# Kernel tuning notes

Hardware: AMD Instinct MI355X
Metric: run time of the kernel (lower is better)

The kernel has to match this reference:

```python
import jax
import jax.numpy as jnp
from jax import lax
import numpy as np

D_MODEL = 1024
BATCH = 16
SEQ = 2048
DEPTH = 2

CTX_LEN = 256
GRID_W = 64
HEAD_DIM = 64

NA_HEADS = 6
NA_WIN_ROWS = 8
NA_WIN_COLS = 16

GLA_HEADS = 4
GLA_DK = 32
GLA_DV = 64
GLA_RANK = 16
GLA_GATE_NORM = 16.0
GLA_CHUNK = 64

GQA_Q_HEADS = 6
GQA_KV_HEADS = 2
GQA_REP = GQA_Q_HEADS // GQA_KV_HEADS
Q_BLOCK = 128
ROPE_THETA = 10000.0
ROPE_AXIS_PAIRS = HEAD_DIM // 4

FFN_HIDDEN = ((8 * D_MODEL + 3 * 256 - 1) // (3 * 256)) * 256

NA_W = NA_HEADS * HEAD_DIM
GLA_KW = GLA_HEADS * GLA_DK
GLA_VW = GLA_HEADS * GLA_DV
GQA_QW = GQA_Q_HEADS * HEAD_DIM
GQA_KVW = GQA_KV_HEADS * HEAD_DIM
MIX_W = NA_W + GLA_VW + GQA_QW
IN_WIDTHS = (NA_W, NA_W, NA_W, GLA_KW, GLA_KW, GLA_VW, GLA_VW, 2 * GLA_RANK, GQA_QW, GQA_KVW, GQA_KVW)
IN_COLS = sum(IN_WIDTHS)
IN_SPLITS = [int(s) for s in np.cumsum(IN_WIDTHS)[:-1]]

DEEPNORM_ALPHA = (2.0 * DEPTH) ** 0.25
DEEPNORM_BETA = (8.0 * DEPTH) ** -0.25
LN_EPS = 1e-5
RMS_EPS = 1e-6


def layer_norm(x, g, b):
    xf = x.astype(jnp.float32)
    mu = jnp.mean(xf, axis=-1, keepdims=True)
    var = jnp.mean(jnp.square(xf - mu), axis=-1, keepdims=True)
    return ((xf - mu) * lax.rsqrt(var + LN_EPS) * g + b).astype(x.dtype)


def rms_norm(x, w):
    xf = x.astype(jnp.float32)
    ms = jnp.mean(jnp.square(xf), axis=-1, keepdims=True)
    return (xf * lax.rsqrt(ms + RMS_EPS) * w).astype(x.dtype)


def modulate(x, shift, scale):
    return x * (1 + scale) + shift


def to_heads(t, n_heads):
    b, n, _ = t.shape
    return t.reshape(b, n, n_heads, -1).transpose(0, 2, 1, 3)


def merge_heads(t):
    b, h, n, d = t.shape
    return t.transpose(0, 2, 1, 3).reshape(b, n, h * d)


def flip_seq(t):
    return jnp.flip(t, axis=2)


def axial_rope_tables(n_tokens):
    t = jnp.arange(n_tokens)
    row = (t // GRID_W).astype(jnp.float32)
    col = (t % GRID_W).astype(jnp.float32)
    inv_freq = ROPE_THETA ** (-jnp.arange(ROPE_AXIS_PAIRS, dtype=jnp.float32) / ROPE_AXIS_PAIRS)
    ang_r = row[:, None] * inv_freq
    ang_c = col[:, None] * inv_freq
    ang = jnp.concatenate([ang_r, ang_r, ang_c, ang_c], axis=-1)
    return jnp.cos(ang), jnp.sin(ang)


def apply_axial_rope(x, cos, sin):
    xf = x.astype(jnp.float32)
    x1, x2, x3, x4 = jnp.split(xf, 4, axis=-1)
    rot = jnp.concatenate([-x2, x1, -x4, x3], axis=-1)
    return (xf * cos + rot * sin).astype(x.dtype)


def context_attention(q, k, v):
    s = jnp.einsum('bgrqd,bgkd->bgrqk', q, k, preferred_element_type=jnp.float32) * (q.shape[-1] ** -0.5)
    p = jax.nn.softmax(s, axis=-1).astype(v.dtype)
    return jnp.einsum('bgrqk,bgkd->bgrqd', p, v)


def neighborhood_attention(q, k, v, k_ctx, v_ctx, rpb):
    B, H, N, d = q.shape
    rows = N // GRID_W
    wr = min(NA_WIN_ROWS, rows)
    scale = d ** -0.5
    qg = q.reshape(B, H, rows, GRID_W, d)
    kg = k.reshape(B, H, rows, GRID_W, d)
    vg = v.reshape(B, H, rows, GRID_W, d)
    cols = jnp.arange(GRID_W)
    col_start = jnp.clip(cols - NA_WIN_COLS // 2, 0, GRID_W - NA_WIN_COLS)
    col_in = (cols[None, :] >= col_start[:, None]) & (cols[None, :] < col_start[:, None] + NA_WIN_COLS)
    dc_idx = jnp.clip(cols[None, :] - cols[:, None], -(NA_WIN_COLS - 1), NA_WIN_COLS - 1) + (NA_WIN_COLS - 1)

    def row_block(r):
        rs = jnp.clip(r - wr // 2, 0, rows - wr)
        q_r = lax.dynamic_index_in_dim(qg, r, axis=2, keepdims=False)
        k_s = lax.dynamic_slice_in_dim(kg, rs, wr, axis=2)
        v_s = lax.dynamic_slice_in_dim(vg, rs, wr, axis=2)
        dr_idx = rs + jnp.arange(wr) - r + (NA_WIN_ROWS - 1)
        bias = rpb[:, dr_idx[None, :, None], dc_idx[:, None, :]]
        s_lat = jnp.einsum('bhqd,bhrkd->bhqrk', q_r, k_s, preferred_element_type=jnp.float32) * scale + bias.astype(jnp.float32)
        s_lat = jnp.where(col_in[:, None, :], s_lat, -jnp.inf).reshape(B, H, GRID_W, wr * GRID_W)
        s_ctx = jnp.einsum('bhqd,bhcd->bhqc', q_r, k_ctx, preferred_element_type=jnp.float32) * scale
        p = jax.nn.softmax(jnp.concatenate([s_lat, s_ctx], axis=-1), axis=-1).astype(v.dtype)
        p_lat = p[..., : wr * GRID_W].reshape(B, H, GRID_W, wr, GRID_W)
        p_ctx = p[..., wr * GRID_W:]
        return jnp.einsum('bhqrk,bhrkd->bhqd', p_lat, v_s) + jnp.einsum('bhqc,bhcd->bhqd', p_ctx, v_ctx)

    o = lax.map(row_block, jnp.arange(rows))
    return o.transpose(1, 2, 0, 3, 4).reshape(B, H, N, d)


def gqa_latent_attention(q, k, v, k_ctx, v_ctx):
    B, G, R, N, d = q.shape
    nb = N // Q_BLOCK
    keys = jnp.concatenate([k, k_ctx], axis=2)
    vals = jnp.concatenate([v, v_ctx], axis=2)
    qb = q.reshape(B, G, R, nb, Q_BLOCK, d).transpose(3, 0, 1, 2, 4, 5)

    def block(q_blk):
        s = jnp.einsum('bgrqd,bgkd->bgrqk', q_blk, keys, preferred_element_type=jnp.float32) * (d ** -0.5)
        p = jax.nn.softmax(s, axis=-1).astype(vals.dtype)
        return jnp.einsum('bgrqk,bgkd->bgrqd', p, vals)

    o = lax.map(block, qb)
    return o.transpose(1, 2, 3, 0, 4, 5).reshape(B, G * R, N, d)


def gla_log_gates(lr, wa2, ba):
    B, N, _ = lr.shape
    z = jnp.einsum('bner,erk->ebnk', lr.reshape(B, N, 2, GLA_RANK), wa2) + ba[:, None, None, :]
    la = jax.nn.log_sigmoid(z.astype(jnp.float32)) / GLA_GATE_NORM
    la = la.reshape(2, B, N, GLA_HEADS, GLA_DK).transpose(0, 1, 3, 2, 4)
    return la[0], la[1]


def gla_chunked(q, k, v, log_a, s0):
    B, H, N, dk = q.shape
    dv = v.shape[-1]
    nc = N // GLA_CHUNK

    def to_chunks(t):
        return t.astype(jnp.float32).reshape(B, H, nc, GLA_CHUNK, t.shape[-1]).transpose(2, 0, 1, 3, 4)

    causal = jnp.tril(jnp.ones((GLA_CHUNK, GLA_CHUNK), dtype=bool))

    def step(S, xs):
        qi, ki, vi, gi = xs
        b = jnp.cumsum(gi, axis=-2)
        b_last = b[..., -1:, :]
        diff = b[..., :, None, :] - b[..., None, :, :]
        decay = jnp.exp(jnp.where(causal[:, :, None], diff, -jnp.inf))
        A = jnp.einsum('bhtd,bhsd,bhtsd->bhts', qi, ki, decay)
        o = jnp.einsum('bhts,bhsv->bhtv', A, vi) + jnp.einsum('bhtd,bhdv->bhtv', qi * jnp.exp(b), S)
        S = jnp.exp(b_last)[..., 0, :, None] * S + jnp.einsum('bhsd,bhsv->bhdv', ki * jnp.exp(b_last - b), vi)
        return S, o

    S, o = lax.scan(step, s0.astype(jnp.float32), (to_chunks(q), to_chunks(k), to_chunks(v), to_chunks(log_a)))
    return o.transpose(1, 2, 0, 3, 4).reshape(B, H, N, dv).astype(v.dtype), S


def gla_final_state(k, v, log_a):
    b = jnp.cumsum(log_a.astype(jnp.float32), axis=2)
    w = jnp.exp(b[:, :, -1:, :] - b)
    return jnp.einsum('bhsd,bhsv->bhdv', k.astype(jnp.float32) * w, v.astype(jnp.float32))


def gla_bidirectional(q, k, v, la_f, la_b, s_f, s_b):
    o_f, s_f_end = gla_chunked(q, k, v, la_f, s_f)
    o_b, s_b_end = gla_chunked(flip_seq(q), flip_seq(k), flip_seq(v), flip_seq(la_b), s_b)
    return o_f + flip_seq(o_b), s_f_end, s_b_end


def gla_output(o, norm_w, g):
    return merge_heads(rms_norm(o, norm_w)) * jax.nn.silu(g)


def token_mixers(u, uc, w_in, rpb, gla_wa2, gla_ba, gla_norm_w, q_norm_w, k_norm_w, rope_cos, rope_sin, ctx_out):
    B, N, _ = u.shape
    (na_q, na_k, na_v, gl_q, gl_k, gl_v, gl_g, gl_lr, ga_q, ga_k, ga_v) = jnp.split(u @ w_in, IN_SPLITS, axis=-1)
    (na_qc, na_kc, na_vc, gl_qc, gl_kc, gl_vc, gl_gc, gl_lrc, ga_qc, ga_kc, ga_vc) = jnp.split(uc @ w_in, IN_SPLITS, axis=-1)

    k_na_c = to_heads(na_kc, NA_HEADS)
    v_na_c = to_heads(na_vc, NA_HEADS)
    o_na = neighborhood_attention(to_heads(na_q, NA_HEADS), to_heads(na_k, NA_HEADS), to_heads(na_v, NA_HEADS), k_na_c, v_na_c, rpb)

    la_f, la_b = gla_log_gates(gl_lr, gla_wa2, gla_ba)
    la_fc, la_bc = gla_log_gates(gl_lrc, gla_wa2, gla_ba)
    k_gl_c = to_heads(gl_kc, GLA_HEADS)
    v_gl_c = to_heads(gl_vc, GLA_HEADS)
    if ctx_out:
        s0 = jnp.zeros((B, GLA_HEADS, GLA_DK, GLA_DV), jnp.float32)
        q_gl_c = to_heads(gl_qc, GLA_HEADS) * GLA_DK ** -0.5
        oc_gl, s_f, s_b = gla_bidirectional(q_gl_c, k_gl_c, v_gl_c, la_fc, la_bc, s0, s0)
    else:
        s_f = gla_final_state(k_gl_c, v_gl_c, la_fc)
        s_b = gla_final_state(flip_seq(k_gl_c), flip_seq(v_gl_c), flip_seq(la_bc))
    o_gl, _, _ = gla_bidirectional(to_heads(gl_q, GLA_HEADS) * GLA_DK ** -0.5, to_heads(gl_k, GLA_HEADS), to_heads(gl_v, GLA_HEADS), la_f, la_b, s_f, s_b)

    q_ga = apply_axial_rope(rms_norm(to_heads(ga_q, GQA_Q_HEADS), q_norm_w), rope_cos, rope_sin)
    k_ga = apply_axial_rope(rms_norm(to_heads(ga_k, GQA_KV_HEADS), k_norm_w), rope_cos, rope_sin)
    k_ga_c = rms_norm(to_heads(ga_kc, GQA_KV_HEADS), k_norm_w)
    v_ga_c = to_heads(ga_vc, GQA_KV_HEADS)
    o_ga = gqa_latent_attention(q_ga.reshape(B, GQA_KV_HEADS, GQA_REP, N, HEAD_DIM), k_ga, to_heads(ga_v, GQA_KV_HEADS), k_ga_c, v_ga_c)

    o = jnp.concatenate([merge_heads(o_na), gla_output(o_gl, gla_norm_w, gl_g), merge_heads(o_ga)], axis=-1)
    if not ctx_out:
        return o, None

    L = uc.shape[1]
    oc_na = context_attention(to_heads(na_qc, NA_HEADS)[:, :, None], k_na_c, v_na_c)[:, :, 0]
    q_ga_c = rms_norm(to_heads(ga_qc, GQA_Q_HEADS), q_norm_w).reshape(B, GQA_KV_HEADS, GQA_REP, L, HEAD_DIM)
    oc_ga = context_attention(q_ga_c, k_ga_c, v_ga_c).reshape(B, GQA_Q_HEADS, L, HEAD_DIM)
    oc = jnp.concatenate([merge_heads(oc_na), gla_output(oc_gl, gla_norm_w, gl_gc), merge_heads(oc_ga)], axis=-1)
    return o, oc


def swiglu(u, w_ffn_in, w_ffn_out):
    a, b = jnp.split(u @ w_ffn_in, 2, axis=-1)
    return (jax.nn.silu(a) * b) @ w_ffn_out


# ... rest of the reference not shown
```

## Files before the change

kernel.hip:

```cpp
#include <hip/hip_runtime.h>
#include <hip/hip_cooperative_groups.h>
#include <cstdio>
#include <cstdint>
namespace cg = cooperative_groups;

#ifndef PM
#define PM 0x1ff
#endif
#ifndef GV
#define GV 0
#endif
#ifndef DUP
#define DUP 0
#endif
#ifndef ONE_LAUNCH
#define ONE_LAUNCH 1
#endif

typedef unsigned short bf16_t;
typedef short bf16x8 __attribute__((ext_vector_type(8)));
typedef short s16x4 __attribute__((ext_vector_type(4)));
typedef float f32x4 __attribute__((ext_vector_type(4)));
typedef float f32x2 __attribute__((ext_vector_type(2)));
typedef unsigned u32x4 __attribute__((ext_vector_type(4)));
typedef unsigned u32x2 __attribute__((ext_vector_type(2)));
#define DI __device__ __forceinline__

constexpr int NB = 16, NSEQ = 2048, LC = 256, DM = 1024;
constexpr int NLAT = NB * NSEQ;
constexpr int NCTX = NB * LC;
constexpr int NROWS = NLAT + NCTX;
constexpr int PC = 2592;
constexpr int NPAD_IN = 2688;
constexpr int FH = 2816;
constexpr int C_NAQ = 0, C_NAK = 384, C_NAV = 768, C_GLQ = 1152, C_GLK = 1280, C_GLV = 1408, C_GLG = 1664,
              C_GAQ = 1920, C_GAK = 2304, C_GAV = 2432, C_GLR = 2560;
constexpr float ALPHA = 1.41421356237f;
constexpr float LOG2E = 1.44269504089f;
constexpr float QSCALE = 0.125f * LOG2E;

constexpr size_t al256(size_t x) { return (x + 255) & ~(size_t)255; }
constexpr size_t OFF_WTIN = 0;
constexpr size_t OFF_WTOUT = OFF_WTIN + al256((size_t)2 * NPAD_IN * 1024 * 2);
constexpr size_t OFF_WTFI = OFF_WTOUT + al256((size_t)2 * 1024 * 1024 * 2);
constexpr size_t OFF_WTFO = OFF_WTFI + al256((size_t)2 * 5632 * 1024 * 2);
constexpr size_t OFF_MOD = OFF_WTFO + al256((size_t)2 * 1024 * FH * 2);
constexpr size_t OFF_TAB = OFF_MOD + al256((size_t)2 * 17 * 6144 * 4);
constexpr size_t OFF_ROPE = OFF_TAB + al256((size_t)2 * 4 * 17 * 1024 * 4);
constexpr size_t OFF_ST1 = OFF_ROPE + al256((size_t)2 * 64 * 16 * 4);
constexpr size_t OFF_ST2 = OFF_ST1 + al256((size_t)NROWS * 16 * 4);
constexpr size_t OFF_LS = OFF_ST2 + al256((size_t)NROWS * 16 * 4);
constexpr size_t OFF_BL = OFF_LS + al256((size_t)NB * 4 * 2 * 36 * 2048 * 4);
constexpr size_t OFF_CTXY2 = OFF_BL + al256((size_t)NB * 4 * 2 * 36 * 32 * 4);
constexpr size_t OFF_UF = OFF_LS;
constexpr size_t OFF_Y1 = OFF_UF + al256((size_t)NROWS * 1024 * 2);
constexpr size_t OFF_P = OFF_Y1 + al256((size_t)NROWS * 1024 * 4);
constexpr size_t OFF_BAR = OFF_P + al256((size_t)NROWS * FH * 2);
constexpr size_t BAR_BYTES = 16384;
constexpr size_t WS_END = OFF_BAR + BAR_BYTES;

constexpr int SMEM_BYTES = 73728 + 6144;
constexpr int NPHASE = 20;

struct Params {
  const float *x, *c, *ctx, *c_ctx, *w_ada, *b_ada, *w_in, *na_rpb, *gla_wa2, *gla_ba, *gla_norm_w, *qnorm_w, *knorm_w,
      *w_out, *ln1_g, *ln1_b, *w_ffn_in, *w_ffn_out, *ln2_g, *ln2_b;
  float* out;
  char* ws;
  int ph_lo, ph_hi;
  int wave_id, pad_;
};

typedef __bf16 bf16x2_t __attribute__((ext_vector_type(2)));
DI unsigned pack2(float lo, float hi) {
  bf16x2_t v = {(__bf16)lo, (__bf16)hi};
  return __builtin_bit_cast(unsigned, v);
}
DI bf16_t f2bf(float f) { return (bf16_t)(pack2(f, 0.f) & 0xffffu); }
DI float bf2f(unsigned h) { return __uint_as_float(h << 16); }
DI float bflo(unsigned u) { return __uint_as_float(u << 16); }
DI float bfhi(unsigned u) { return __uint_as_float(u & 0xffff0000u); }
DI f32x4 mfma16(bf16x8 a, bf16x8 b, f32x4 c) { return __builtin_amdgcn_mfma_f32_16x16x32_bf16(a, b, c, 0, 0, 0); }
DI float siluf(float x) { return x / (1.f + __expf(-x)); }
DI int tidx(const Params& p) {
  int t = (p.wave_id << 6) | (int)__builtin_amdgcn_mbcnt_hi(~0u, __builtin_amdgcn_mbcnt_lo(~0u, 0u));
  asm volatile("" : "+v"(t));
  return t;
}
DI float shx(float v, int m) { return __shfl_xor(v, m, 64); }

DI int dest_row(int kind, int n) {
  if (kind == 0) return n < 1920 ? n : (n < 1952 ? n + 640 : n - 32);
  if (kind == 2) { int q = n / FH, hd = n - q * FH; return (hd >> 6) * 128 + ((hd >> 5) & 1) * 64 + q * 32 + (hd & 31); }
  return n;
}

DI void wt_tile(const Params& p, const float* __restrict__ src, int K, int N, int kt, int nt, bf16_t* __restrict__ dst, int dstStride, int kind, char* smem) {
  float* tile = (float*)smem;
  const int tid = tidx(p), k0 = kt * 64, n0 = nt * 64;
#pragma unroll 4
  for (int ii = 0; ii < 16; ++ii) {
    int i = (tid >> 6) + 4 * ii, j = tid & 63, n = n0 + j;
    tile[i * 65 + j] = (n < N) ? src[(size_t)(k0 + i) * N + n] : 0.f;
  }
  __syncthreads();
#pragma unroll 4
  for (int ii = 0; ii < 16; ++ii) {
    int jj = (tid >> 6) + 4 * ii, kk = tid & 63, n = n0 + jj;
    if (n < N) dst[((size_t)((k0 + kk) >> 5) * dstStride + dest_row(kind, n)) * 32 + ((k0 + kk) & 31)] = f2bf(tile[kk * 65 + jj]);
  }
}

DI void mod_item(const Params& p, int l, int cgi, char* smem) {
  float* sc = (float*)smem;
  float* red = sc + 17 * 256;
  const int tid = tidx(p), col = tid & 31, kg = tid >> 5, n = cgi * 32 + col;
  float acc[17];
#pragma unroll
  for (int r = 0; r < 17; ++r) acc[r] = 0.f;
  const float* w = p.w_ada + (size_t)l * 1024 * 6144 + n;
  for (int kc = 0; kc < 4; ++kc) {
    __syncthreads();
#pragma unroll
    for (int r = 0; r < 17; ++r) {
      float v = (r < 16) ? p.c[r * 1024 + kc * 256 + tid] : p.c_ctx[kc * 256 + tid];
      sc[r * 256 + tid] = siluf(v);
    }
    __syncthreads();
#pragma unroll 4
    for (int kk = 0; kk < 32; ++kk) {
      int kl = kg * 32 + kk;
      float wv = w[(size_t)(kc * 256 + kl) * 6144];
#pragma unroll
      for (int r = 0; r < 17; ++r) acc[r] += sc[r * 256 + kl] * wv;
    }
  }
#pragma unroll
  for (int r = 0; r < 17; ++r) red[(kg * 17 + r) * 32 + col] = acc[r];
  __syncthreads();
  float* MOD = (float*)(p.ws + OFF_MOD);
  for (int o = tid; o < 17 * 32; o += 256) {
    int r = o >> 5, cc = o & 31;
    float s = p.b_ada[l * 6144 + cgi * 32 + cc];
#pragma unroll
    for (int g = 0; g < 8; ++g) s += red[(g * 17 + r) * 32 + cc];
    MOD[((size_t)l * 17 + r) * 6144 + cgi * 32 + cc] = s;
  }
}

DI void phase_prepA(const Params& p, char* smem) {
  const int tid = tidx(p);
  for (int it = blockIdx.x; it < 6435; it += gridDim.x) {
    __syncthreads();
    if (it < 6048) {
      int l = it / 3024, r = it % 3024;
      if (r < 656) wt_tile(p, p.w_in + (size_t)l * 1024 * 2592, 1024, 2592, r / 41, r % 41, (bf16_t*)(p.ws + OFF_WTIN) + (size_t)l * NPAD_IN * 1024, NPAD_IN, 0, smem);
      else if (r < 912) { r -= 656; wt_tile(p, p.w_out + (size_t)l * 1024 * 1024, 1024, 1024, r / 16, r % 16, (bf16_t*)(p.ws + OFF_WTOUT) + (size_t)l * 1024 * 1024, 1024, 1, smem); }
      else if (r < 2320) { r -= 912; wt_tile(p, p.w_ffn_in + (size_t)l * 1024 * 5632, 1024, 5632, r / 88, r % 88, (bf16_t*)(p.ws + OFF_WTFI) + (size_t)l * 5632 * 1024, 5632, 2, smem); }
      else { r -= 2320; wt_tile(p, p.w_ffn_out + (size_t)l * FH * 1024, FH, 1024, r / 16, r % 16, (bf16_t*)(p.ws + OFF_WTFO) + (size_t)l * 1024 * FH, 1024, 1, smem); }
    } else if (it < 6050) {
      int l = it - 6048;
      for (int i = tid; i < 32 * 384; i += 256) {
        u32x4* d = (u32x4*)((bf16_t*)(p.ws + OFF_WTIN) + (size_t)l * NPAD_IN * 1024 + ((size_t)(i / 384) * NPAD_IN + 2592) * 32);
        d[i % 384] = (u32x4){0u, 0u, 0u, 0u};
      }
    } else if (it < 6434) {
      int r = it - 6050;
      mod_item(p, r / 192, r % 192, smem);
    } else {
      float* rc = (float*)(p.ws + OFF_ROPE);
      for (int i = tid; i < 1024; i += 256) {
        int pos = i >> 4, f = i & 15;
        float invf = powf(10000.f, -(float)f / 16.f);
        float ang = (float)pos * invf;
        rc[i] = cosf(ang);
        rc[1024 + i] = sinf(ang);
      }
    }
  }
}

DI void phase_prepB(const Params& p) {
  const float* MOD = (const float*)(p.ws + OFF_MOD);
  float* TAB = (float*)(p.ws + OFF_TAB);
  for (int i = blockIdx.x * 256 + tidx(p); i < 2 * 17 * 1024; i += gridDim.x * 256) {
    int k = i & 1023, b = (i >> 10) % 17, l = i / (17 * 1024);
    const float* m = MOD + ((size_t)l * 17 + b) * 6144;
    float sh1 = m[k], sc1 = m[1024 + k], sh2 = m[3072 + k], sc2 = m[4096 + k];
    float g0 = (l == 0) ? 1.f : p.ln2_g[k], b0 = (l == 0) ? 0.f : p.ln2_b[k];
    float* t = TAB + (size_t)l * 4 * 17 * 1024 + b * 1024 + k;
    t[0 * 17 * 1024] = g0 * (1.f + sc1);
    t[1 * 17 * 1024] = b0 * (1.f + sc1) + sh1;
    t[2 * 17 * 1024] = p.ln1_g[l * 1024 + k] * (1.f + sc2);
    t[3 * 17 * 1024] = p.ln1_b[l * 1024 + k] * (1.f + sc2) + sh2;
  }
}

DI void row_stats(const float* st, float& mu, float& rs) {
  const f32x4* s4 = (const f32x4*)st;
  f32x4 a = s4[0], b = s4[1], c = s4[2], d = s4[3];
  float S = a.x + a.z + b.x + b.z + c.x + c.z + d.x + d.z;
  float SS = a.y + a.w + b.y + b.w + c.y + c.w + d.y + d.w;
  mu = S * (1.f / 1024.f);
  float var = fmaxf(SS * (1.f / 1024.f) - mu * mu, 0.f);
  rs = rsqrtf(var + 1e-5f);
}

template <int MODE, int VAR = 0>
DI void gemm_tile(const Params& p, int l, int tm, int tn, char* smem) {
  constexpr int K = (MODE == 3) ? FH : 1024;
  constexpr int NK = K / 32;
  char* As = smem;
// ... 316 lines not shown
    for (int mt = 0; mt < 4; ++mt)
      if (mt >= mt_lo && mt <= mt_hi) {
        kf[mt][0] = *(const bf16x8*)(Kb + koff + mt * 2048 + kx0);
        kf[mt][1] = *(const bf16x8*)(Kb + koff + mt * 2048 + kx1);
      }
    bf16x8 pf[NH][2];
    f32x4 s[NH][4];
#pragma unroll
    for (int hh = 0; hh < NH; ++hh)
#pragma unroll
      for (int mt = 0; mt < 4; ++mt) {
        if (mt >= mt_lo && mt <= mt_hi) {
          s[hh][mt] = mfma16(kf[mt][0], qf[hh][0], (f32x4){0.f, 0.f, 0.f, 0.f});
          s[hh][mt] = mfma16(kf[mt][1], qf[hh][1], s[hh][mt]);
        } else s[hh][mt] = (f32x4){-1e30f, -1e30f, -1e30f, -1e30f};
      }
    if (msk) {
#pragma unroll
      for (int hh = 0; hh < NH; ++hh)
#pragma unroll
        for (int mt = 0; mt < 4; ++mt)
          if (mt >= mt_lo && mt <= mt_hi) {
#pragma unroll
            for (int j = 0; j < 4; ++j) {
              int kc = mt * 16 + fq * 4 + j;
              bool valid = (kc >= cs) && (kc < cs + 16);
              int bi = min(max(kc - qj, -15), 15);
              s[hh][mt][j] = valid ? s[hh][mt][j] + rpbs[(dr0 + kb) * 31 + bi + 15] : -1e30f;
            }
          }
    }
#pragma unroll
    for (int hh = 0; hh < NH; ++hh) {
      float mx = fmaxf(fmaxf(fmaxf(s[hh][0][0], s[hh][0][1]), fmaxf(s[hh][0][2], s[hh][0][3])), fmaxf(fmaxf(s[hh][1][0], s[hh][1][1]), fmaxf(s[hh][1][2], s[hh][1][3])));
      mx = fmaxf(mx, fmaxf(fmaxf(fmaxf(s[hh][2][0], s[hh][2][1]), fmaxf(s[hh][2][2], s[hh][2][3])), fmaxf(fmaxf(s[hh][3][0], s[hh][3][1]), fmaxf(s[hh][3][2], s[hh][3][3]))));
      mx = fmaxf(mx, shx(mx, 16)); mx = fmaxf(mx, shx(mx, 32));
      const float mnew = fmaxf(mrun[hh], mx);
      const float alpha = __builtin_amdgcn_exp2f(mrun[hh] - mnew);
      mrun[hh] = mnew;
      const f32x4 av = (f32x4){alpha, alpha, alpha, alpha}, mv = (f32x4){mnew, mnew, mnew, mnew};
      lsum[hh] = lsum[hh] * av;
#pragma unroll
      for (int i = 0; i < 4; ++i) o[hh][i] = o[hh][i] * av;
#pragma unroll
      for (int mt = 0; mt < 4; ++mt) {
        f32x4 d = s[hh][mt] - mv;
        d[0] = __builtin_amdgcn_exp2f(d[0]); d[1] = __builtin_amdgcn_exp2f(d[1]); d[2] = __builtin_amdgcn_exp2f(d[2]); d[3] = __builtin_amdgcn_exp2f(d[3]);
        s[hh][mt] = d;
      }
#pragma unroll
      for (int kp = 0; kp < 2; ++kp) {
        u32x4 pk;
        pk.x = pack2(s[hh][2 * kp][0], s[hh][2 * kp][1]); pk.y = pack2(s[hh][2 * kp][2], s[hh][2 * kp][3]);
        pk.z = pack2(s[hh][2 * kp + 1][0], s[hh][2 * kp + 1][1]); pk.w = pack2(s[hh][2 * kp + 1][2], s[hh][2 * kp + 1][3]);
        pf[hh][kp] = __builtin_bit_cast(bf16x8, pk);
      }
    }
#pragma unroll
    for (int kp = 0; kp < 2; ++kp) {
      if ((kp == 0 && mt_lo <= 1) || (kp == 1 && mt_hi >= 2)) {
#pragma unroll
        for (int hh = 0; hh < NH; ++hh) lsum[hh] = mfma16(ones, pf[hh][kp], lsum[hh]);
        s16x4 vl[4], vh[4];
        {
          const unsigned a0 = (unsigned)(size_t)(Vb + voff + kp * 4096 + (((0 + ((fr & 3) >> 1)) ^ vr7) * 16));
          const unsigned a1 = (unsigned)(size_t)(Vb + voff + kp * 4096 + (((2 + ((fr & 3) >> 1)) ^ vr7) * 16));
          const unsigned a2 = (unsigned)(size_t)(Vb + voff + kp * 4096 + (((4 + ((fr & 3) >> 1)) ^ vr7) * 16));
          const unsigned a3 = (unsigned)(size_t)(Vb + voff + kp * 4096 + (((6 + ((fr & 3) >> 1)) ^ vr7) * 16));
          asm volatile(
              "ds_read_b64_tr_b16 %0, %8\n\tds_read_b64_tr_b16 %1, %8 offset:2048\n\t"
              "ds_read_b64_tr_b16 %2, %9\n\tds_read_b64_tr_b16 %3, %9 offset:2048\n\t"
              "ds_read_b64_tr_b16 %4, %10\n\tds_read_b64_tr_b16 %5, %10 offset:2048\n\t"
              "ds_read_b64_tr_b16 %6, %11\n\tds_read_b64_tr_b16 %7, %11 offset:2048\n\t"
              "s_waitcnt lgkmcnt(0)"
              : "=&v"(vl[0]), "=&v"(vh[0]), "=&v"(vl[1]), "=&v"(vh[1]), "=&v"(vl[2]), "=&v"(vh[2]), "=&v"(vl[3]), "=&v"(vh[3])
              : "v"(a0), "v"(a1), "v"(a2), "v"(a3)
              : "memory");
        }
#pragma unroll
        for (int dt = 0; dt < 4; ++dt) {
          bf16x8 vf = __builtin_shufflevector(vl[dt], vh[dt], 0, 1, 2, 3, 4, 5, 6, 7);
#pragma unroll
          for (int hh = 0; hh < NH; ++hh) o[hh][dt] = mfma16(vf, pf[hh][kp], o[hh][dt]);
        }
      }
    }
    if (kb + 2 < nb) asm volatile("s_waitcnt vmcnt(4) lgkmcnt(0)" ::: "memory");
    else asm volatile("s_waitcnt vmcnt(0) lgkmcnt(0)" ::: "memory");
    __builtin_amdgcn_s_barrier();
    asm volatile("" ::: "memory");
    sc = (sc == 2) ? 0 : sc + 1;
  }
#pragma unroll
  for (int hh = 0; hh < NH; ++hh) {
    const float inv = 1.f / lsum[hh][0];
    bf16_t* op = dry ? (bf16_t*)(p.ws + OFF_Y1) + (size_t)((qrow0 + w * 16 + fr) & 16383) * PC + qcol + hh * 64 + fq * 4
                     : P + (size_t)(qrow0 + w * 16 + fr) * PC + qcol + hh * 64 + fq * 4;
#pragma unroll
    for (int dt = 0; dt < 4; ++dt) {
      u32x2 u; u.x = pack2(o[hh][dt][0] * inv, o[hh][dt][1] * inv); u.y = pack2(o[hh][dt][2] * inv, o[hh][dt][3] * inv);
      *(u32x2*)(op + dt * 16) = u;
    }
  }
}

DI float logsig(float z) { return fminf(z, 0.f) - __logf(1.f + __expf(-fabsf(z))); }
DI int chunk_row0(int b, int cidx) { return cidx < 4 ? NLAT + b * LC + cidx * 64 : b * NSEQ + (cidx - 4) * 64; }
DI int chain_pos(int cidx, int dir) { return dir == 0 ? cidx : (cidx < 4 ? 3 - cidx : 39 - cidx); }

DI void gla_gates(const Params& p, int l, int h, int dir, int row0, float* bs, float* lrs, float* was, float* segt) {
  const int tid = tidx(p);
  const bf16_t* P = (const bf16_t*)(p.ws + OFF_P);
  {
    int s = tid >> 2, r4 = (tid & 3) * 4;
    u32x2 u = *(const u32x2*)(P + (size_t)(row0 + s) * PC + C_GLR + dir * 16 + r4);
    lrs[s * 17 + r4] = bflo(u.x); lrs[s * 17 + r4 + 1] = bfhi(u.x); lrs[s * 17 + r4 + 2] = bflo(u.y); lrs[s * 17 + r4 + 3] = bfhi(u.y);
    for (int i = tid; i < 512; i += 256) was[i] = p.gla_wa2[(((size_t)l * 2 + dir) * 16 + (i >> 5)) * 128 + h * 32 + (i & 31)];
  }
  __syncthreads();
  const int d = tid & 31, sg = tid >> 5;
  const float ba = p.gla_ba[(l * 2 + dir) * 128 + h * 32 + d];
  float la[8];
#pragma unroll
  for (int i = 0; i < 8; ++i) {
    int s = sg * 8 + i;
    float z = ba;
#pragma unroll
    for (int r = 0; r < 16; ++r) z += lrs[s * 17 + r] * was[r * 32 + d];
    la[i] = logsig(z) * (1.f / 16.f);
  }
  if (dir == 0) {
#pragma unroll
    for (int i = 1; i < 8; ++i) la[i] += la[i - 1];
    segt[sg * 32 + d] = la[7];
  } else {
#pragma unroll
    for (int i = 6; i >= 0; --i) la[i] += la[i + 1];
    segt[sg * 32 + d] = la[0];
  }
  __syncthreads();
  float pre = 0.f;
#pragma unroll
  for (int g = 0; g < 8; ++g) {
    float v = segt[g * 32 + d];
    if (dir == 0 ? (g < sg) : (g > sg)) pre += v;
  }
#pragma unroll
  for (int i = 0; i < 8; ++i) bs[(sg * 8 + i) * 33 + d] = la[i] + pre;
  __syncthreads();
}

DI void gla_passA(const Params& p, int l, int item, char* smem) {
  float* bs = (float*)smem;
  float* kw = bs + 64 * 33;
  float* vs = kw + 64 * 32;
  float* lrs = vs + 64 * 64;
  float* was = lrs + 64 * 17;
  float* segt = was + 512;
  const int tid = tidx(p);
  int dir = item & 1, cidx = (item >> 1) % 36, bh = item / 72, h = bh & 3, b = bh >> 2;
  const int row0 = chunk_row0(b, cidx);
  const bf16_t* P = (const bf16_t*)(p.ws + OFF_P);
  __syncthreads();
  gla_gates(p, l, h, dir, row0, bs, lrs, was, segt);
  {
    int s = tid >> 2, d8 = (tid & 3) * 8;
    u32x4 u = *(const u32x4*)(P + (size_t)(row0 + s) * PC + C_GLK + h * 32 + d8);
    unsigned uu[4] = {u.x, u.y, u.z, u.w};
    const int slast = dir == 0 ? 63 : 0;
#pragma unroll
    for (int e = 0; e < 4; ++e) {
      int d0 = d8 + 2 * e;
      kw[s * 32 + d0] = bflo(uu[e]) * __expf(bs[slast * 33 + d0] - bs[s * 33 + d0]);
      kw[s * 32 + d0 + 1] = bfhi(uu[e]) * __expf(bs[slast * 33 + d0 + 1] - bs[s * 33 + d0 + 1]);
    }
    int v16 = (tid & 3) * 16;
#pragma unroll
    for (int q = 0; q < 2; ++q) {
      u32x4 w = *(const u32x4*)(P + (size_t)(row0 + s) * PC + C_GLV + h * 64 + v16 + q * 8);
      unsigned ww[4] = {w.x, w.y, w.z, w.w};
#pragma unroll
      for (int e = 0; e < 4; ++e) { vs[s * 64 + v16 + q * 8 + 2 * e] = bflo(ww[e]); vs[s * 64 + v16 + q * 8 + 2 * e + 1] = bfhi(ww[e]); }
    }
  }
  __syncthreads();
  const int v = tid & 63, dg = (tid >> 6) * 8;
  float acc[8];
#pragma unroll
  for (int i = 0; i < 8; ++i) acc[i] = 0.f;
  for (int s = 0; s < 64; ++s) {
    float vv = vs[s * 64 + v];
    f32x4 k0 = *(const f32x4*)(kw + s * 32 + dg), k1 = *(const f32x4*)(kw + s * 32 + dg + 4);
    acc[0] += k0.x * vv; acc[1] += k0.y * vv; acc[2] += k0.z * vv; acc[3] += k0.w * vv;
    acc[4] += k1.x * vv; acc[5] += k1.y * vv; acc[6] += k1.z * vv; acc[7] += k1.w * vv;
  }
  const int pos = chain_pos(cidx, dir);
  float* LS = (float*)(p.ws + OFF_LS) + ((size_t)((b * 4 + h) * 2 + dir) * 36 + pos) * 2048;
#pragma unroll
  for (int i = 0; i < 8; ++i) LS[(dg + i) * 64 + v] = acc[i];
  if (tid < 32) {
    float* BL = (float*)(p.ws + OFF_BL) + ((size_t)((b * 4 + h) * 2 + dir) * 36 + pos) * 32;
    BL[tid] = bs[(dir == 0 ? 63 : 0) * 33 + tid];
  }
}

DI void gla_scan(const Params& p, int item) {
  const int tid = tidx(p);
  const int chain = item >> 3, e = (item & 7) * 256 + tid, d = e >> 6;
  float* LS = (float*)(p.ws + OFF_LS) + (size_t)chain * 36 * 2048 + e;
  const float* BL = (const float*)(p.ws + OFF_BL) + (size_t)chain * 36 * 32 + d;
  float S = 0.f;
#pragma unroll 6
  for (int pos = 0; pos < 36; ++pos) {
    float x = LS[(size_t)pos * 2048], bl = BL[pos * 32];
    LS[(size_t)pos * 2048] = S;
    S = __expf(bl) * S + x;
  }
}

DI void gla_passB(const Params& p, int l, int b, int h, int cidx, char* smem, bool dry = false) {
  float* bs = (float*)smem;
  bf16_t* Qe = (bf16_t*)(bs + 64 * 33);
  bf16_t* Ke = Qe + 64 * 40;
  bf16_t* Vs = Ke + 64 * 40;
  bf16_t* S0 = Vs + 64 * 72;
  float* lrs = (float*)(S0 + 32 * 72);
  float* was = lrs + 64 * 17;
  float* segt = was + 512;
  const int tid = tidx(p), lane = tid & 63, w = tid >> 6, fr = lane & 15, fq = lane >> 4;
  const int row0 = chunk_row0(b, cidx);
  bf16_t* P = (bf16_t*)(p.ws + OFF_P);
  f32x4 o[4];
#pragma unroll
  for (int i = 0; i < 4; ++i) o[i] = (f32x4){0.f, 0.f, 0.f, 0.f};
  __syncthreads();
  {
    int s = tid >> 2, v16 = (tid & 3) * 16;
    const bf16_t* vp = P + (size_t)(row0 + s) * PC + C_GLV + h * 64 + v16;
    *(u32x4*)(Vs + s * 72 + v16) = *(const u32x4*)vp;
    *(u32x4*)(Vs + s * 72 + v16 + 8) = *(const u32x4*)(vp + 8);
  }
  for (int dir = 0; dir < 2; ++dir) {
    gla_gates(p, l, h, dir, row0, bs, lrs, was, segt);
    {
      int s = tid >> 2, d8 = (tid & 3) * 8;
      u32x4 uq = *(const u32x4*)(P + (size_t)(row0 + s) * PC + C_GLQ + h * 32 + d8);
      u32x4 uk = *(const u32x4*)(P + (size_t)(row0 + s) * PC + C_GLK + h * 32 + d8);
      u32x4 oq, ok;
#pragma unroll
      for (int e = 0; e < 4; ++e) {
        int d0 = d8 + 2 * e;
        float b0 = bs[s * 33 + d0], b1 = bs[s * 33 + d0 + 1];
        oq[e] = pack2(bflo(uq[e]) * __expf(b0), bfhi(uq[e]) * __expf(b1));
        ok[e] = pack2(bflo(uk[e]) * __expf(-b0), bfhi(uk[e]) * __expf(-b1));
      }
      *(u32x4*)(Qe + s * 40 + d8) = oq;
      *(u32x4*)(Ke + s * 40 + d8) = ok;
      const int pos = chain_pos(cidx, dir);
      const float* LS = (const float*)(p.ws + OFF_LS) + ((size_t)((b * 4 + h) * 2 + dir) * 36 + pos) * 2048;
      int d = tid >> 3, v8 = (tid & 7) * 8;
      f32x4 s0 = *(const f32x4*)(LS + d * 64 + v8), s1 = *(const f32x4*)(LS + d * 64 + v8 + 4);
      u32x4 os;
      os.x = pack2(s0.x, s0.y); os.y = pack2(s0.z, s0.w); os.z = pack2(s1.x, s1.y); os.w = pack2(s1.z, s1.w);
      *(u32x4*)(S0 + d * 72 + v8) = os;
    }
    __syncthreads();
    {
      const bf16x8 qf = *(const bf16x8*)(Qe + (w * 16 + fr) * 40 + fq * 8);
      f32x4 at[4];
#pragma unroll
      for (int mt = 0; mt < 4; ++mt) {
        const bool need = dir == 0 ? (mt <= w) : (mt >= w);
        if (need) {
          const bf16x8 kf = *(const bf16x8*)(Ke + (mt * 16 + fr) * 40 + fq * 8);
          at[mt] = mfma16(kf, qf, (f32x4){0.f, 0.f, 0.f, 0.f});
          if (mt == w) {
#pragma unroll
            for (int j = 0; j < 4; ++j) {
              const int sI = fq * 4 + j;
              const bool keep = dir == 0 ? (sI <= fr) : (sI >= fr);
              at[mt][j] = keep ? at[mt][j] : 0.f;
            }
          }
        } else at[mt] = (f32x4){0.f, 0.f, 0.f, 0.f};
      }
#pragma unroll
      for (int kp = 0; kp < 2; ++kp) {
        const bool needp = dir == 0 ? (2 * kp <= w) : (2 * kp + 1 >= w);
        if (needp) {
          u32x4 pk;
          pk.x = pack2(at[2 * kp][0], at[2 * kp][1]); pk.y = pack2(at[2 * kp][2], at[2 * kp][3]);
          pk.z = pack2(at[2 * kp + 1][0], at[2 * kp + 1][1]); pk.w = pack2(at[2 * kp + 1][2], at[2 * kp + 1][3]);
          const bf16x8 pf = __builtin_bit_cast(bf16x8, pk);
#pragma unroll
          for (int dt = 0; dt < 4; ++dt) {
            const bf16_t* vp = Vs + (kp * 32 + fq * 4 + (fr >> 2)) * 72 + dt * 16 + (fr & 3) * 4;
            s16x4 lo = __builtin_amdgcn_ds_read_tr16_b64_v4i16((lds_s16x4*)vp);
            s16x4 hi = __builtin_amdgcn_ds_read_tr16_b64_v4i16((lds_s16x4*)(vp + 16 * 72));
            bf16x8 vf = __builtin_shufflevector(lo, hi, 0, 1, 2, 3, 4, 5, 6, 7);
            o[dt] = mfma16(vf, pf, o[dt]);
          }
        }
      }
#pragma unroll
      for (int dt = 0; dt < 4; ++dt) {
        const bf16_t* sp = S0 + (fq * 8 + (fr >> 2)) * 72 + dt * 16 + (fr & 3) * 4;
        s16x4 lo = __builtin_amdgcn_ds_read_tr16_b64_v4i16((lds_s16x4*)sp);
        s16x4 hi = __builtin_amdgcn_ds_read_tr16_b64_v4i16((lds_s16x4*)(sp + 4 * 72));
        bf16x8 sf = __builtin_shufflevector(lo, hi, 0, 1, 2, 3, 4, 5, 6, 7);
        o[dt] = mfma16(sf, qf, o[dt]);
      }
    }
    __syncthreads();
  }
  float ss = 0.f;
#pragma unroll
  for (int dt = 0; dt < 4; ++dt) ss += o[dt][0] * o[dt][0] + o[dt][1] * o[dt][1] + o[dt][2] * o[dt][2] + o[dt][3] * o[dt][3];
  ss += shx(ss, 16); ss += shx(ss, 32);
  const float inv = rsqrtf(ss * (1.f / 64.f) + 1e-6f);
#pragma unroll
  for (int dt = 0; dt < 4; ++dt) {
    const f32x4 nw = *(const f32x4*)(p.gla_norm_w + l * 64 + dt * 16 + fq * 4);
    bf16_t* gp = P + (size_t)(row0 + w * 16 + fr) * PC + C_GLG + h * 64 + dt * 16 + fq * 4;
    u32x2 g = *(const u32x2*)gp;
    u32x2 u;
    u.x = pack2(o[dt][0] * inv * nw.x * siluf(bflo(g.x)), o[dt][1] * inv * nw.y * siluf(bfhi(g.x)));
    u.y = pack2(o[dt][2] * inv * nw.z * siluf(bflo(g.y)), o[dt][3] * inv * nw.w * siluf(bfhi(g.y)));
    if (dry) gp = (bf16_t*)(p.ws + OFF_Y1) + (size_t)((row0 + w * 16 + fr) & 16383) * PC + C_GLG + h * 64 + dt * 16 + fq * 4;
    *(u32x2*)gp = u;
  }
}

DI void phase_mixA(const Params& p, int l, char* smem, bool dry = false, int only = 3) {
  const int NGQA = NB * 2 * 32, NGLA = NB * 4 * 36 * 2;
  for (int it = blockIdx.x; it < NGQA + NGLA; it += gridDim.x) {
    if (it < NGQA) {
      if (!(only & 1)) continue;
      int b = it >> 6, rem = it & 63, g = rem >> 5, qt = rem & 31;
      attn_item<3>(p, b * NSEQ + qt * 64, C_GAQ + g * 192, C_GAK + g * 64, C_GAV + g * 64, b * NSEQ, 32, NLAT + b * LC, 4, false, 0, nullptr, smem, dry);
    } else if (only & 2) gla_passA(p, l, it - NGQA, smem);
  }
}
DI void phase_mixS(const Params& p, int l, char* smem, bool dry = false) {
  const int NSC = NB * 4 * 2 * 8, NNA = NB * 6 * 32, NCG = (l == 0) ? NB * 2 * 4 : 0, NCN = (l == 0) ? NB * 6 * 4 : 0;
  for (int it = blockIdx.x; it < NSC + NNA + NCG + NCN; it += gridDim.x) {
    if (it < NSC) {
      if (!dry) gla_scan(p, it);
    } else if (it < NSC + NNA) {
      int i = it - NSC, b = i / 192, rem = i % 192, h = rem >> 5, r = rem & 31;
      int rs = min(max(r - 4, 0), 24);
      attn_item<1>(p, b * NSEQ + r * 64, C_NAQ + h * 64, C_NAK + h * 64, C_NAV + h * 64, b * NSEQ + rs * 64, 8, NLAT + b * LC, 4, true, rs - r + 7,
                   p.na_rpb + ((size_t)l * 6 + h) * 465, smem, dry);
    } else if (it < NSC + NNA + NCG) {
      int i = it - NSC - NNA, b = i >> 3, g = (i >> 2) & 1, qt = i & 3;
      attn_item<3>(p, NLAT + b * LC + qt * 64, C_GAQ + g * 192, C_GAK + g * 64, C_GAV + g * 64, 0, 0, NLAT + b * LC, 4, false, 0, nullptr, smem, dry);
    } else {
      int i = it - NSC - NNA - NCG, b = i / 24, rem = i % 24, h = rem >> 2, qt = rem & 3;
      attn_item<1>(p, NLAT + b * LC + qt * 64, C_NAQ + h * 64, C_NAK + h * 64, C_NAV + h * 64, 0, 0, NLAT + b * LC, 4, false, 0, nullptr, smem, dry);
    }
  }
}
DI void phase_mixB(const Params& p, int l, char* smem, bool dry = false) {
  const int cpl = (l == 0) ? 36 : 32;
  const int NGLB = NB * 4 * cpl;
  for (int it = blockIdx.x; it < NGLB; it += gridDim.x) {
    int cc = it % cpl, bh = it / cpl;
    gla_passB(p, l, bh >> 2, bh & 3, cc + (36 - cpl), smem, dry);
  }
}

DI void phase_final(const Params& p) {
  const int lane = tidx(p) & 63, w = tidx(p) >> 6;
  const float* g = p.ln2_g + 1024; const float* bb = p.ln2_b + 1024;
  for (int r = blockIdx.x * 4 + w; r < NLAT; r += gridDim.x * 4) {
    float* row = p.out + (size_t)r * 1024;
    f32x4 v[4];
    float s = 0.f;
#pragma unroll
    for (int i = 0; i < 4; ++i) { v[i] = *(const f32x4*)(row + i * 256 + lane * 4); s += v[i].x + v[i].y + v[i].z + v[i].w; }
#pragma unroll
    for (int m = 1; m < 64; m <<= 1) s += shx(s, m);
    float mu = s * (1.f / 1024.f), ss = 0.f;
#pragma unroll
    for (int i = 0; i < 4; ++i) { float a = v[i].x - mu, b = v[i].y - mu, c = v[i].z - mu, d = v[i].w - mu; ss += a * a + b * b + c * c + d * d; }
#pragma unroll
    for (int m = 1; m < 64; m <<= 1) ss += shx(ss, m);
    float rs = rsqrtf(ss * (1.f / 1024.f) + 1e-5f);
#pragma unroll
    for (int i = 0; i < 4; ++i) {
      f32x4 gg = *(const f32x4*)(g + i * 256 + lane * 4), be = *(const f32x4*)(bb + i * 256 + lane * 4), o;
      o.x = (v[i].x - mu) * rs * gg.x + be.x; o.y = (v[i].y - mu) * rs * gg.y + be.y;
      o.z = (v[i].z - mu) * rs * gg.z + be.z; o.w = (v[i].w - mu) * rs * gg.w + be.w;
      *(f32x4*)(row + i * 256 + lane * 4) = o;
    }
  }
}

DI void phase_uconv(const Params& p, int kind, int l) {
  const int tid = tidx(p), lane = tid & 63, w = tid >> 6;
  const int nrows = (kind == 1 && l == 1) ? NLAT : NROWS;
  const float* MODb = (const float*)(p.ws + OFF_MOD);
  const float* TABb = (const float*)(p.ws + OFF_TAB) + (size_t)l * 4 * 17 * 1024;
  for (int r = blockIdx.x * 4 + w; r < nrows; r += gridDim.x * 4) {
    const bool lat = r < NLAT;
    const int b = lat ? r / NSEQ : 16;
    const float* src; const float* st = nullptr; bf16_t* dstb;
    if (kind == 0) {
      if (l == 0) src = lat ? p.x + (size_t)r * 1024 : p.ctx + (size_t)(r - NLAT) * 1024;
      else { src = lat ? p.out + (size_t)r * 1024 : (const float*)(p.ws + OFF_CTXY2) + (size_t)(r - NLAT) * 1024; st = (const float*)(p.ws + OFF_ST2) + (size_t)r * 16; }
      dstb = (bf16_t*)(p.ws + OFF_Y1);
    } else {
      src = (const float*)(p.ws + OFF_Y1) + (size_t)r * 1024; st = (const float*)(p.ws + OFF_ST1) + (size_t)r * 16;
      dstb = (bf16_t*)(p.ws + OFF_UF);
    }
    float mu = 0.f, rs = 1.f;
    if (st) row_stats(st, mu, rs);
    const bool raw = (kind == 0 && l == 0);
    const float* t1 = raw ? MODb + (size_t)b * 6144 + 1024 : TABb + (size_t)(kind * 2) * 17 * 1024 + b * 1024;
    const float* t2 = raw ? MODb + (size_t)b * 6144 : TABb + (size_t)(kind * 2 + 1) * 17 * 1024 + b * 1024;
#pragma unroll
    for (int i = 0; i < 4; ++i) {
      const int k = i * 256 + lane * 4;
      f32x4 v = *(const f32x4*)(src + k), a = *(const f32x4*)(t1 + k), c = *(const f32x4*)(t2 + k);
      if (raw) { a.x += 1.f; a.y += 1.f; a.z += 1.f; a.w += 1.f; }
      u32x2 u;
      u.x = pack2((v.x - mu) * rs * a.x + c.x, (v.y - mu) * rs * a.y + c.y);
      u.y = pack2((v.z - mu) * rs * a.z + c.z, (v.w - mu) * rs * a.w + c.w);
      *(u32x2*)(dstb + ((size_t)(k >> 5) * NROWS + r) * 32 + (k & 31)) = u;
    }
  }
}

#define XB_TMO      128
#define XB_XCNT(j)  (256  + 64 * (j))
#define XB_XSUB(j)  (1280 + 64 * (j))
#define XB_XGEN(j)  (2304 + 64 * (j))
#define XB_TOP      3328
#define XB_TOPGEN   3392
#define XCD_BAR_WORDS 3456
#define XB_SPIN_CAP (1u << 18)
#define LAS __attribute__((address_space(3)))

__device__ __forceinline__ unsigned xb_ld(unsigned* p)              { return __hip_atomic_load(p, __ATOMIC_RELAXED, __HIP_MEMORY_SCOPE_AGENT); }
__device__ __forceinline__ unsigned xb_add(unsigned* p, unsigned v) { return __hip_atomic_fetch_add(p, v, __ATOMIC_RELAXED, __HIP_MEMORY_SCOPE_AGENT); }
__device__ __forceinline__ unsigned xb_xcc_id() { return (unsigned)__builtin_amdgcn_s_getreg((3 << 11) | 20) & 0xFu; }
#define XB_SPIN(cond, bar) do { unsigned _sp = 0; while (cond) { __builtin_amdgcn_s_sleep(1); \
    if ((++_sp & 255u) == 0u) { if (xb_ld(&(bar)[XB_TMO])) break; if (_sp > XB_SPIN_CAP) { atomicAdd(&(bar)[XB_TMO], 1u); break; } } } } while (0)

struct XcdBarrier {
    unsigned* bar; unsigned x;
    volatile LAS unsigned* st;
};

__device__ __forceinline__ XcdBarrier xcd_barrier_post(unsigned* bar, volatile LAS unsigned* st) {
    XcdBarrier b; b.bar = bar; b.x = xb_xcc_id(); b.st = st;
    if (threadIdx.x == 0) (void)xb_add(&bar[XB_XCNT(b.x)], 1u);
    return b;
}
__device__ __forceinline__ void xcd_barrier_complete(unsigned* bar, unsigned x, unsigned& nloc, unsigned& nx) {
    const unsigned G = gridDim.x * gridDim.y * gridDim.z;
    unsigned sum, cnt, mine, sp = 0u;
    for (;;) {
        sum = 0u; cnt = 0u; mine = 0u;
#pragma unroll
        for (unsigned j = 0; j < 16; ++j) { const unsigned c = xb_ld(&bar[XB_XCNT(j)]); sum += c; cnt += (c > 0u) ? 1u : 0u; mine = (j == x) ? c : mine; }
        if (sum == G) break;
        __builtin_amdgcn_s_sleep(1);
        if ((++sp & 255u) == 0u) { if (xb_ld(&bar[XB_TMO])) break; if (sp > XB_SPIN_CAP) { atomicAdd(&bar[XB_TMO], 1u); break; } }
    }
    nloc = mine > 0u ? mine : 1u; nx = cnt > 0u ? cnt : 1u;
}

__device__ __forceinline__ void xcd_barrier(const XcdBarrier& b) {
    asm volatile("s_waitcnt vmcnt(0)" ::: "memory");
    __syncthreads();
    if (threadIdx.x == 0) {
        unsigned* bar = b.bar;
        __builtin_amdgcn_s_waitcnt(0);
        unsigned nloc = b.st[0], nx = b.st[1];
        if (nloc == 0u) { xcd_barrier_complete(bar, b.x, nloc, nx); b.st[0] = nloc; b.st[1] = nx; }
        const unsigned old = xb_add(&bar[XB_XSUB(b.x)], 1u);
        const unsigned gen = old / nloc;
        if (old + 1u == (gen + 1u) * nloc) {
            __builtin_amdgcn_fence(__ATOMIC_RELEASE, "agent");
            asm volatile("s_waitcnt vmcnt(0)" ::: "memory");
            const unsigned og = xb_add(&bar[XB_TOP], 1u);
            const unsigned tg = og / nx;
// ... 82 lines not shown
```

Measured before the change: 3.757 ms.

## Merge GLA passA directions, use MFMA for chunk states, cache gate cumsums

```diff
diff --git a/kernel.hip b/kernel.hip
--- a/kernel.hip
+++ b/kernel.hip
@@ -57,7 +57,8 @@
 constexpr size_t OFF_P = OFF_Y1 + al256((size_t)NROWS * 1024 * 4);
 constexpr size_t OFF_BAR = OFF_P + al256((size_t)NROWS * FH * 2);
 constexpr size_t BAR_BYTES = 16384;
-constexpr size_t WS_END = OFF_BAR + BAR_BYTES;
+constexpr size_t OFF_BS = OFF_BAR + BAR_BYTES;
+constexpr size_t WS_END = OFF_BS + al256((size_t)NB * 4 * 2 * 36 * 2048 * 4);
 
 constexpr int SMEM_BYTES = 73728 + 6144;
 constexpr int NPHASE = 20;
@@ -680,55 +681,71 @@
 
 DI void gla_passA(const Params& p, int l, int item, char* smem) {
   float* bs = (float*)smem;
-  float* kw = bs + 64 * 33;
-  float* vs = kw + 64 * 32;
-  float* lrs = vs + 64 * 64;
+  bf16_t* Kw = (bf16_t*)(bs + 64 * 33);
+  bf16_t* Vs = Kw + 64 * 40;
+  float* lrs = (float*)(Vs + 64 * 72);
   float* was = lrs + 64 * 17;
   float* segt = was + 512;
-  const int tid = tidx(p);
-  int dir = item & 1, cidx = (item >> 1) % 36, bh = item / 72, h = bh & 3, b = bh >> 2;
+  const int tid = tidx(p), lane = tid & 63, w = tid >> 6, fr = lane & 15, fq = lane >> 4;
+  const int cidx = item % 36, bh = item / 36, h = bh & 3, b = bh >> 2;
   const int row0 = chunk_row0(b, cidx);
   const bf16_t* P = (const bf16_t*)(p.ws + OFF_P);
   __syncthreads();
-  gla_gates(p, l, h, dir, row0, bs, lrs, was, segt);
   {
-    int s = tid >> 2, d8 = (tid & 3) * 8;
-    u32x4 u = *(const u32x4*)(P + (size_t)(row0 + s) * PC + C_GLK + h * 32 + d8);
-    unsigned uu[4] = {u.x, u.y, u.z, u.w};
-    const int slast = dir == 0 ? 63 : 0;
-#pragma unroll
-    for (int e = 0; e < 4; ++e) {
-      int d0 = d8 + 2 * e;
-      kw[s * 32 + d0] = bflo(uu[e]) * __expf(bs[slast * 33 + d0] - bs[s * 33 + d0]);
-      kw[s * 32 + d0 + 1] = bfhi(uu[e]) * __expf(bs[slast * 33 + d0 + 1] - bs[s * 33 + d0 + 1]);
-    }
-    int v16 = (tid & 3) * 16;
-#pragma unroll
-    for (int q = 0; q < 2; ++q) {
-      u32x4 w = *(const u32x4*)(P + (size_t)(row0 + s) * PC + C_GLV + h * 64 + v16 + q * 8);
-      unsigned ww[4] = {w.x, w.y, w.z, w.w};
-#pragma unroll
-      for (int e = 0; e < 4; ++e) { vs[s * 64 + v16 + q * 8 + 2 * e] = bflo(ww[e]); vs[s * 64 + v16 + q * 8 + 2 * e + 1] = bfhi(ww[e]); }
-    }
-  }
-  __syncthreads();
-  const int v = tid & 63, dg = (tid >> 6) * 8;
-  float acc[8];
-#pragma unroll
-  for (int i = 0; i < 8; ++i) acc[i] = 0.f;
-  for (int s = 0; s < 64; ++s) {
-    float vv = vs[s * 64 + v];
-    f32x4 k0 = *(const f32x4*)(kw + s * 32 + dg), k1 = *(const f32x4*)(kw + s * 32 + dg + 4);
-    acc[0] += k0.x * vv; acc[1] += k0.y * vv; acc[2] += k0.z * vv; acc[3] += k0.w * vv;
-    acc[4] += k1.x * vv; acc[5] += k1.y * vv; acc[6] += k1.z * vv; acc[7] += k1.w * vv;
-  }
-  const int pos = chain_pos(cidx, dir);
-  float* LS = (float*)(p.ws + OFF_LS) + ((size_t)((b * 4 + h) * 2 + dir) * 36 + pos) * 2048;
-#pragma unroll
-  for (int i = 0; i < 8; ++i) LS[(dg + i) * 64 + v] = acc[i];
-  if (tid < 32) {
-    float* BL = (float*)(p.ws + OFF_BL) + ((size_t)((b * 4 + h) * 2 + dir) * 36 + pos) * 32;
-    BL[tid] = bs[(dir == 0 ? 63 : 0) * 33 + tid];
+    int s = tid >> 2, v16 = (tid & 3) * 16;
+    const bf16_t* vp = P + (size_t)(row0 + s) * PC + C_GLV + h * 64 + v16;
+    *(u32x4*)(Vs + s * 72 + v16) = *(const u32x4*)vp;
+    *(u32x4*)(Vs + s * 72 + v16 + 8) = *(const u32x4*)(vp + 8);
+  }
+  for (int dir = 0; dir < 2; ++dir) {
+    gla_gates(p, l, h, dir, row0, bs, lrs, was, segt);
+    const int pos = chain_pos(cidx, dir);
+    const size_t chain = (size_t)((b * 4 + h) * 2 + dir) * 36;
+    {
+      int s = tid >> 2, d8 = (tid & 3) * 8;
+      const int slast = dir == 0 ? 63 : 0;
+      u32x4 uk = *(const u32x4*)(P + (size_t)(row0 + s) * PC + C_GLK + h * 32 + d8);
+      float bv[8];
+#pragma unroll
+      for (int e = 0; e < 8; ++e) bv[e] = bs[s * 33 + d8 + e];
+      float* BS = (float*)(p.ws + OFF_BS) + (chain + cidx) * 2048 + s * 32 + d8;
+      *(f32x4*)BS = (f32x4){bv[0], bv[1], bv[2], bv[3]};
+      *(f32x4*)(BS + 4) = (f32x4){bv[4], bv[5], bv[6], bv[7]};
+      u32x4 ok;
+#pragma unroll
+      for (int e = 0; e < 4; ++e) {
+        int d0 = d8 + 2 * e;
+        ok[e] = pack2(bflo(uk[e]) * __expf(bs[slast * 33 + d0] - bv[2 * e]), bfhi(uk[e]) * __expf(bs[slast * 33 + d0 + 1] - bv[2 * e + 1]));
+      }
+      *(u32x4*)(Kw + s * 40 + d8) = ok;
+      if (tid < 32) ((float*)(p.ws + OFF_BL))[(chain + pos) * 32 + tid] = bs[slast * 33 + tid];
+    }
+    __syncthreads();
+    {
+      f32x4 acc[2];
+      acc[0] = (f32x4){0.f, 0.f, 0.f, 0.f}; acc[1] = acc[0];
+#pragma unroll
+      for (int ks = 0; ks < 2; ++ks) {
+        const bf16_t* vp = Vs + (ks * 32 + fq * 8 + (fr >> 2)) * 72 + w * 16 + (fr & 3) * 4;
+        s16x4 vlo = __builtin_amdgcn_ds_read_tr16_b64_v4i16((lds_s16x4*)vp);
+        s16x4 vhi = __builtin_amdgcn_ds_read_tr16_b64_v4i16((lds_s16x4*)(vp + 4 * 72));
+        const bf16x8 vf = __builtin_shufflevector(vlo, vhi, 0, 1, 2, 3, 4, 5, 6, 7);
+#pragma unroll
+        for (int mt = 0; mt < 2; ++mt) {
+          const bf16_t* kp = Kw + (ks * 32 + fq * 8 + (fr >> 2)) * 40 + mt * 16 + (fr & 3) * 4;
+          s16x4 klo = __builtin_amdgcn_ds_read_tr16_b64_v4i16((lds_s16x4*)kp);
+          s16x4 khi = __builtin_amdgcn_ds_read_tr16_b64_v4i16((lds_s16x4*)(kp + 4 * 40));
+          const bf16x8 kf = __builtin_shufflevector(klo, khi, 0, 1, 2, 3, 4, 5, 6, 7);
+          acc[mt] = mfma16(kf, vf, acc[mt]);
+        }
+      }
+      float* LS = (float*)(p.ws + OFF_LS) + (chain + pos) * 2048;
+#pragma unroll
+      for (int mt = 0; mt < 2; ++mt)
+#pragma unroll
+        for (int j = 0; j < 4; ++j) LS[(mt * 16 + fq * 4 + j) * 64 + w * 16 + fr] = acc[mt][j];
+    }
+    __syncthreads();
   }
 }
 
@@ -769,16 +786,18 @@
     *(u32x4*)(Vs + s * 72 + v16 + 8) = *(const u32x4*)(vp + 8);
   }
   for (int dir = 0; dir < 2; ++dir) {
-    gla_gates(p, l, h, dir, row0, bs, lrs, was, segt);
     {
       int s = tid >> 2, d8 = (tid & 3) * 8;
+      const float* BS = (const float*)(p.ws + OFF_BS) + ((size_t)((b * 4 + h) * 2 + dir) * 36 + cidx) * 2048 + s * 32 + d8;
+      const f32x4 bA = *(const f32x4*)BS, bB = *(const f32x4*)(BS + 4);
+      const float bv[8] = {bA.x, bA.y, bA.z, bA.w, bB.x, bB.y, bB.z, bB.w};
       u32x4 uq = *(const u32x4*)(P + (size_t)(row0 + s) * PC + C_GLQ + h * 32 + d8);
       u32x4 uk = *(const u32x4*)(P + (size_t)(row0 + s) * PC + C_GLK + h * 32 + d8);
       u32x4 oq, ok;
 #pragma unroll
       for (int e = 0; e < 4; ++e) {
         int d0 = d8 + 2 * e;
-        float b0 = bs[s * 33 + d0], b1 = bs[s * 33 + d0 + 1];
+        float b0 = bv[2 * e], b1 = bv[2 * e + 1];
         oq[e] = pack2(bflo(uq[e]) * __expf(b0), bfhi(uq[e]) * __expf(b1));
         ok[e] = pack2(bflo(uk[e]) * __expf(-b0), bfhi(uk[e]) * __expf(-b1));
       }
@@ -860,7 +879,7 @@
 }
 
 DI void phase_mixA(const Params& p, int l, char* smem, bool dry = false, int only = 3) {
-  const int NGQA = NB * 2 * 32, NGLA = NB * 4 * 36 * 2;
+  const int NGQA = NB * 2 * 32, NGLA = NB * 4 * 36;
   for (int it = blockIdx.x; it < NGQA + NGLA; it += gridDim.x) {
     if (it < NGQA) {
       if (!(only & 1)) continue;
```

Measured after the change: 3.619 ms. -3.7%, faster.
